# Kernel optimization log

Hardware: AMD Instinct MI355X
Metric: run time of the kernel (lower is better)

The kernel has to match this reference:

```python
import jax, jax.numpy as jnp
from jax import lax

D_MODEL = 1024
BATCH = 4
SEQ = 8192
DEPTH = 2

GRID_W = 64
CTX_LEN = 256
N_EVEN = (DEPTH + 1) // 2
N_ODD = DEPTH // 2

HEAD_DIM = 64
ATT_HEADS = D_MODEL // (2 * HEAD_DIM)
KV_HEADS = ATT_HEADS // 4
Q_DIM = ATT_HEADS * HEAD_DIM
KV_DIM = KV_HEADS * HEAD_DIM
ATT_COLS = Q_DIM + 2 * KV_DIM
WINDOW = 128
BLOCK = 128
SPAN = BLOCK + 2 * WINDOW
AXIS_DIM = HEAD_DIM // 2
ROPE_BASE = 10000.0

RWKV_N = 64
RWKV_HEADS = D_MODEL // (2 * RWKV_N)
RWKV_DIM = RWKV_HEADS * RWKV_N
DECAY_LORA = 64
ICLR_LORA = 64
GATE_LORA = 128
RWKV_COLS = 3 * RWKV_DIM + DECAY_LORA + ICLR_LORA + GATE_LORA
RWKV_SPLITS = [RWKV_DIM, 2 * RWKV_DIM, 3 * RWKV_DIM,
               3 * RWKV_DIM + DECAY_LORA, 3 * RWKV_DIM + DECAY_LORA + ICLR_LORA]
IN_COLS = ATT_COLS + RWKV_COLS

FOURIER_GROUPS = 4

D_FF = 4 * D_MODEL
N_MOD = 6
NORM_EPS = 1e-6
GN_EPS = 64e-5
NEG_INF = -1e30


def rmsnorm(z, g):
    zf = z.astype(jnp.float32)
    zf = zf * lax.rsqrt(jnp.mean(zf * zf, axis=-1, keepdims=True) + NORM_EPS)
    return zf.astype(z.dtype) * g


def modulate(h, shift, scale):
    return h * (1 + scale) + shift


def axial_angles(T):
    rows = T // GRID_W
    row = jnp.broadcast_to(jnp.arange(rows, dtype=jnp.float32)[:, None], (rows, GRID_W)).reshape(T)
    col = jnp.broadcast_to(jnp.arange(GRID_W, dtype=jnp.float32)[None, :], (rows, GRID_W)).reshape(T)
    inv = ROPE_BASE ** (-jnp.arange(0, AXIS_DIM, 2, dtype=jnp.float32) / AXIS_DIM)
    return row[:, None] * inv, col[:, None] * inv


def rope_half(x, ang):
    cos = jnp.cos(ang)[None, :, None, :].astype(x.dtype)
    sin = jnp.sin(ang)[None, :, None, :].astype(x.dtype)
    x1, x2 = x[..., :AXIS_DIM // 2], x[..., AXIS_DIM // 2:]
    return jnp.concatenate([x1 * cos - x2 * sin, x1 * sin + x2 * cos], axis=-1)


def axial_rope(x, ang_r, ang_c):
    return jnp.concatenate([rope_half(x[..., :AXIS_DIM], ang_r),
                            rope_half(x[..., AXIS_DIM:], ang_c)], axis=-1)


def window_attention(q, k, v, kc, vc, sink):
    B, T = q.shape[0], q.shape[1]
    C = kc.shape[1]
    G = ATT_HEADS // KV_HEADS
    nb = T // BLOCK
    scale = HEAD_DIM ** -0.5
    qb = jnp.moveaxis(q.reshape(B, nb, BLOCK, KV_HEADS, G, HEAD_DIM), 1, 0)
    pad = ((0, 0), (WINDOW, WINDOW), (0, 0), (0, 0))
    kp = jnp.pad(k, pad)
    vp = jnp.pad(v, pad)
    sink_logit = jnp.broadcast_to(sink.astype(jnp.float32).reshape(1, KV_HEADS, G, 1, 1),
                                  (B, KV_HEADS, G, BLOCK, 1))
    offs_q = jnp.arange(BLOCK)
    offs_k = jnp.arange(SPAN) - WINDOW

    def one_block(args):
        i, qi = args
        start = i * BLOCK
        ki = lax.dynamic_slice_in_dim(kp, start, SPAN, axis=1)
        vi = lax.dynamic_slice_in_dim(vp, start, SPAN, axis=1)
        qpos = start + offs_q
        kpos = start + offs_k
        valid = ((jnp.abs(kpos[None, :] - qpos[:, None]) <= WINDOW)
                 & (kpos >= 0)[None, :] & (kpos < T)[None, :])
        s_loc = jnp.einsum('bqhgd,bkhd->bhgqk', qi, ki).astype(jnp.float32) * scale
        s_loc = jnp.where(valid, s_loc, NEG_INF)
        s_ctx = jnp.einsum('bqhgd,bkhd->bhgqk', qi, kc).astype(jnp.float32) * scale
        p = jax.nn.softmax(jnp.concatenate([s_loc, s_ctx, sink_logit], axis=-1), axis=-1).astype(vi.dtype)
        return (jnp.einsum('bhgqk,bkhd->bqhgd', p[..., :SPAN], vi)
                + jnp.einsum('bhgqk,bkhd->bqhgd', p[..., SPAN:SPAN + C], vc))

    out = lax.map(one_block, (jnp.arange(nb), qb))
    return jnp.moveaxis(out, 0, 1).reshape(B, T, Q_DIM)


def context_attention(qc, kc, vc, sink):
    B, C = qc.shape[0], qc.shape[1]
    G = ATT_HEADS // KV_HEADS
    qg = qc.reshape(B, C, KV_HEADS, G, HEAD_DIM)
    s = jnp.einsum('bqhgd,bkhd->bhgqk', qg, kc).astype(jnp.float32) * HEAD_DIM ** -0.5
    sink_logit = jnp.broadcast_to(sink.astype(jnp.float32).reshape(1, KV_HEADS, G, 1, 1),
                                  (B, KV_HEADS, G, C, 1))
    p = jax.nn.softmax(jnp.concatenate([s, sink_logit], axis=-1), axis=-1)[..., :C].astype(vc.dtype)
    return jnp.einsum('bhgqk,bkhd->bqhgd', p, vc).reshape(B, C, Q_DIM)


def centred_shift(z, mu_prev, mu_next):
    prev = jnp.pad(z, ((0, 0), (1, 0), (0, 0)))[:, :-1]
    nxt = jnp.pad(z, ((0, 0), (0, 1), (0, 0)))[:, 1:]
    return z + mu_prev * (prev - z) + mu_next * (nxt - z)


def rwkv_prep(zb, w0, w2, a0, a2, k_k, k_a):
    zb = zb.astype(jnp.float32)
    B, L = zb.shape[0], zb.shape[1]
    r, k, v, wl, al, gl = jnp.split(zb, RWKV_SPLITS, axis=-1)
    heads = lambda t: t.reshape(B, L, RWKV_HEADS, RWKV_N)
    kk = heads(k * k_k)
    kk = kk * lax.rsqrt(jnp.sum(kk * kk, axis=-1, keepdims=True) + 1e-12)
    dirs = []
    for d in range(2):
        w_log = -jax.nn.softplus(-(w0[d] + jnp.tanh(wl) @ w2[d])) - 0.5
        decay = jnp.exp(-jnp.exp(w_log))
        a = jax.nn.sigmoid(a0[d] + al @ a2[d])
        kd = k * (1 + (a - 1) * k_a)
        dirs.append((heads(decay), heads(kd), heads(a)))
    return heads(r), heads(k), heads(v), kk, dirs, gl


def rwkv_scan(state0, r, decay, k, v, kk, a, reverse):
    def step(S, inp):
        r_t, w_t, k_t, v_t, kk_t, a_t = inp
        s_kk = jnp.einsum('bhvk,bhk->bhv', S, kk_t)
        S = (S * w_t[:, :, None, :]
             - s_kk[..., None] * (kk_t * a_t)[:, :, None, :]
             + v_t[..., None] * k_t[:, :, None, :])
        return S, jnp.einsum('bhvk,bhk->bhv', S, r_t)
    xs = tuple(jnp.moveaxis(t, 1, 0) for t in (r, decay, k, v, kk, a))
    state, ys = lax.scan(step, state0, xs, reverse=reverse)
    return state, jnp.moveaxis(ys, 0, 1)


def rwkv_readout(y, r, k, v, gl, g2, r_k, lnx_g, lnx_b):
    B, L = y.shape[0], y.shape[1]
    mean = jnp.mean(y, axis=-1, keepdims=True)
    var = jnp.mean(jnp.square(y - mean), axis=-1, keepdims=True)
    yn = ((y - mean) * lax.rsqrt(var + GN_EPS)).reshape(B, L, RWKV_DIM) * lnx_g + lnx_b
    bonus = (jnp.sum(r * k * r_k, axis=-1, keepdims=True) * v).reshape(B, L, RWKV_DIM)
    g = jax.nn.sigmoid(gl) @ g2
    return (yn + bonus) * g


def rwkv_mixer(zb, zbc, w0, w2, a0, a2, g2, k_k, k_a, r_k, lnx_g, lnx_b, need_ctx):
    rc, kc, vc, kkc, dirs_c, glc = rwkv_prep(zbc, w0, w2, a0, a2, k_k, k_a)
    r, k, v, kk, dirs, gl = rwkv_prep(zb, w0, w2, a0, a2, k_k, k_a)
    B = zb.shape[0]
    s0 = jnp.zeros((B, RWKV_HEADS, RWKV_N, RWKV_N), jnp.float32)
    y = 0.0
    yc = 0.0
    for d, rev in ((0, False), (1, True)):
        dec_c, kd_c, a_c = dirs_c[d]
        s_ctx, yc_d = rwkv_scan(s0, rc, dec_c, kd_c, vc, kkc, a_c, rev)
        dec, kd, a = dirs[d]
        _, y_d = rwkv_scan(s_ctx, r, dec, kd, v, kk, a, rev)
        y = y + y_d
        yc = yc + yc_d
    out = rwkv_readout(y, r, k, v, gl, g2, r_k, lnx_g, lnx_b)
    out_c = rwkv_readout(yc, rc, kc, vc, glc, g2, r_k, lnx_g, lnx_b) if need_ctx else None
    return out, out_c


def hybrid_ab_mixer(h, hc, w_in, w_out, sink, mu_prev, mu_next, w0, w2, a0, a2, g2,
                    k_k, k_a, r_k, lnx_g, lnx_b, ang_r, ang_c, need_ctx):
    B, T = h.shape[0], h.shape[1]
    C = hc.shape[1]
    z = h @ w_in
    zc = hc @ w_in
    q = axial_rope(z[..., :Q_DIM].reshape(B, T, ATT_HEADS, HEAD_DIM), ang_r, ang_c)
    k = axial_rope(z[..., Q_DIM:Q_DIM + KV_DIM].reshape(B, T, KV_HEADS, HEAD_DIM), ang_r, ang_c)
    v = z[..., Q_DIM + KV_DIM:ATT_COLS].reshape(B, T, KV_HEADS, HEAD_DIM)
    qc = zc[..., :Q_DIM].reshape(B, C, ATT_HEADS, HEAD_DIM)
    kc = zc[..., Q_DIM:Q_DIM + KV_DIM].reshape(B, C, KV_HEADS, HEAD_DIM)
    vc = zc[..., Q_DIM + KV_DIM:ATT_COLS].reshape(B, C, KV_HEADS, HEAD_DIM)
    att = window_attention(q, k, v, kc, vc, sink)
    rw, rwc = rwkv_mixer(centred_shift(z[..., ATT_COLS:], mu_prev, mu_next),
                         centred_shift(zc[..., ATT_COLS:], mu_prev, mu_next),
                         w0, w2, a0, a2, g2, k_k, k_a, r_k, lnx_g, lnx_b, need_ctx)
    out = jnp.concatenate([att, rw.astype(att.dtype)], axis=-1) @ w_out
    if need_ctx:
        att_c = context_attention(qc, kc, vc, sink)
        out_c = jnp.concatenate([att_c, rwc.astype(att_c.dtype)], axis=-1) @ w_out
    else:
        out_c = None
    return out, out_c


def fourier_mixer(h, w_out):
    B, L, D = h.shape
    hg = h.astype(jnp.float32).reshape(B, L, FOURIER_GROUPS, D // FOURIER_GROUPS)
    f = jnp.fft.fft2(hg, axes=(1, 3), norm="ortho").real
    return f.reshape(B, L, D).astype(h.dtype) @ w_out


def channel_mlp(h, w1, w2):
    return jnp.square(jax.nn.relu(h @ w1)) @ w2


def setup_inputs(seed: int = 0) -> dict:
    key = jax.random.key(seed)
    ks = iter(jax.random.split(key, 40))
    nrm = lambda shape, s: jax.random.normal(next(ks), shape, jnp.float32) * s
    uni = lambda shape: jax.random.uniform(next(ks), shape, jnp.float32, 0.0, 0.6)
    D = D_MODEL
    return {
        "x": nrm((BATCH, SEQ, D), 1.0),
        "c": nrm((BATCH, D), 1.0),
        "ctx": nrm((BATCH, CTX_LEN, D), 1.0),
        "c_ctx": nrm((D,), 1.0),
        "ada_w": nrm((DEPTH, D, N_MOD * D), 0.5 * D ** -0.5),
        "ada_b": nrm((DEPTH, N_MOD * D), 0.01),
        "norm1_g": 1.0 + nrm((DEPTH, D), 0.02),
        "norm2_g": 1.0 + nrm((DEPTH, D), 0.02),
        "mix_w_in": nrm((N_EVEN, D, IN_COLS), D ** -0.5),
        "mix_w_out": nrm((N_EVEN, Q_DIM + RWKV_DIM, D), (Q_DIM + RWKV_DIM) ** -0.5),
        "attn_sink": nrm((N_EVEN, ATT_HEADS), 0.5),
        "shift_mu_prev": uni((N_EVEN, RWKV_COLS)),
        "shift_mu_next": uni((N_EVEN, RWKV_COLS)),
        "decay_w0": nrm((N_EVEN, 2, RWKV_DIM), 0.5),
        "decay_w2": nrm((N_EVEN, 2, DECAY_LORA, RWKV_DIM), 0.1),
        "iclr_a0": nrm((N_EVEN, 2, RWKV_DIM), 0.5),
        "iclr_a2": nrm((N_EVEN, 2, ICLR_LORA, RWKV_DIM), 0.1),
        "gate_g2": nrm((N_EVEN, GATE_LORA, RWKV_DIM), GATE_LORA ** -0.5),
        "key_kk": 0.85 + nrm((N_EVEN, RWKV_DIM), 0.05),
        "key_ka": 1.0 + nrm((N_EVEN, RWKV_DIM), 0.05),
        "bonus_rk": nrm((N_EVEN, RWKV_HEADS, RWKV_N), 0.1),
        "lnx_g": 1.0 + nrm((N_EVEN, RWKV_DIM), 0.02),
        "lnx_b": nrm((N_EVEN, RWKV_DIM), 0.01),
        "fourier_w_out": nrm((N_ODD, D, D), D ** -0.5),
        "mlp_w1": nrm((DEPTH, D, D_FF), D ** -0.5),
        "mlp_w2": nrm((DEPTH, D_FF, D), D_FF ** -0.5),
        "final_g": 1.0 + nrm((D,), 0.02),
    }

# ... rest of the reference not shown
```

## Files before the change

kernel.hip:

```cpp
#include <hip/hip_runtime.h>
#include <hip/hip_cooperative_groups.h>
#include <cstdio>
#include <cstdint>
namespace cg = cooperative_groups;
namespace pg8 {
#define PG8_LAS __attribute__((address_space(3)))
typedef unsigned short bf16_t;
typedef short bf16x8 __attribute__((ext_vector_type(8)));
typedef float f32x4 __attribute__((ext_vector_type(4)));
typedef unsigned u32x4 __attribute__((ext_vector_type(4)));
constexpr int BM = 256, BK = 64, HALF = 128, HTB = HALF * BK * 2  , STAGE_BYTES = 8 * HTB, NXCD = 8, WGM = 8;

__host__ __device__ __forceinline__ int lds_byte(int r, int c) { const int st = (r >> 4) * 2 + (c >> 5), rr = r & 15, cc = c & 31, ob = rr * 64 + cc * 2; return st * 1024 + (ob ^ (((ob >> 9) & 1) << 5)); }
__host__ __device__ __forceinline__ void stage_rc(int b, int& R, int& C) { const int st = b / 1024, sb = b % 1024, swz = sb ^ (((sb >> 9) & 1) << 5); R = (st >> 1) * 16 + swz / 64; C = (st & 1) * 32 + (swz % 64) / 2; }
__host__ __device__ __forceinline__ int perm32(int rho) { const int n = rho >> 4, i = rho & 15; return 8 * (i >> 2) + 4 * n + (i & 3); }

struct Unit { int pm, pn; };
struct Gemm { const bf16_t* A; const bf16_t* Bt; int M, N, K; };

struct StaticOrder {
    int nM, nN, nwg, G, c;
    __host__ __device__ void init(int M, int N, int G_, int c_) { nM = M / BM; nN = N / BM; nwg = nM * nN; G = G_; c = c_; }
    __host__ __device__ bool next(int i, Unit& u) const {
        const long L = (long)i * G + c; if (L >= nwg) return false;
// ... 808 lines not shown
    constexpr int IPB = 64 * NCHUNK / 256;
    const int chain = F.vcu / (NCHUNK / IPB), b = chain >> 4, h = (chain >> 1) & 7, d = chain & 1, cfirst = (F.vcu % (NCHUNK / IPB)) * IPB;
    const int lwhich = w >> 2, ltb = (w >> 1) & 1, lcb = w & 1;
    bf16x8 wfrag[4]; float lbias;
    { const int chn = h * 64 + 32 * lcb + r32; const bf16* Bt = (lwhich ? A2T : W2T) + (size_t)(d * 512 + chn) * 64;
#pragma unroll
      for (int ks = 0; ks < 4; ++ks) wfrag[ks] = *(const bf16x8*)(Bt + 16 * ks + 8 * hi);
      lbias = (lwhich ? A_.in[I_IA0] : A_.in[I_DW0])[d * 512 + chn]; }
    const float kkc = A_.in[I_KK][h * 64 + (F.tid & 63)], kac = A_.in[I_KA][h * 64 + (F.tid & 63)];
    v4u pf_l1, pf_l2, pf_r, pf_k, pf_v; float pf_in = 0.f;
    const int ptok = F.tid >> 3, pc16 = F.tid & 7;
#define CHA_PREFETCH(cc) do { const int row_ = ROWOF(64 * (cc) + ptok); \
        pf_l1 = *(const v4u*)(LIN + (size_t)row_ * 128 + pc16 * 8); pf_l2 = *(const v4u*)(LIN + (size_t)row_ * 128 + 64 + pc16 * 8); \
        const bf16* zp_ = ZS + (size_t)row_ * 1536 + h * 64 + pc16 * 8; pf_r = *(const v4u*)zp_; pf_k = *(const v4u*)(zp_ + 512); pf_v = *(const v4u*)(zp_ + 1024); \
        if (F.tid < 64) pf_in = INVN[(size_t)ROWOF(64 * (cc) + F.tid) * 8 + h]; } while (0)
#define CHA_STAGE() do { *(LAS v4u*)(sL1 + ptok * SP + pc16 * 16) = pf_l1; *(LAS v4u*)(sL2 + ptok * SP + pc16 * 16) = pf_l2; \
        *(LAS v4u*)(sR0 + ptok * SP + pc16 * 16) = pf_r; *(LAS v4u*)(sK0 + ptok * SP + pc16 * 16) = pf_k; *(LAS v4u*)(sV0 + ptok * SP + pc16 * 16) = pf_v; \
        if (F.tid < 64) SEG[9 * 64 + F.tid] = pf_in; } while (0)
    __syncthreads();
    CHA_PREFETCH(cfirst); CHA_STAGE();
    CHA_PREFETCH(cfirst + 1);
#pragma unroll 1
    for (int ii = 0; ii < IPB; ++ii) {
        const int c = cfirst + ii, inst = chain * NCHUNK + c;
        const bool latent = c >= CTXL / 64;
        __syncthreads();
        ALOOP(0) { f32x16 acc = {};
#pragma unroll
          for (int ks = 0; ks < 4; ++ks) acc = mfma32(ldA(lwhich ? sL2 : sL1, 32 * ltb, ks, r32, hi), wfrag[ks], acc);
#pragma unroll
          for (int r = 0; r < 16; ++r) { const int tok = 32 * ltb + (r & 3) + 8 * (r >> 2) + 4 * hi; const float x = lbias + acc[r];
              const float sg = __builtin_amdgcn_rcpf(1.f + __expf(-x));
              if (lwhich == 0) LWf[tok * 64 + 32 * lcb + r32] = -0.6065306597126334f * sg; else AAf[tok * 64 + 32 * lcb + r32] = sg; }
        }
        __syncthreads();
        {
            const int ch = F.tid & 63, seg = F.tid >> 6;
            float lw[8], aa[8], rr[8], kx[8], inn[8]; bf16 vraw[8];
#pragma unroll
            for (int e = 0; e < 8; ++e) vraw[e] = *(const LAS bf16*)(sV0 + (8 * seg + e) * SP + ch * 2);
#pragma unroll
            for (int e = 0; e < 8; ++e) { const int tok = 8 * seg + e; lw[e] = LWf[tok * 64 + ch]; aa[e] = AAf[tok * 64 + ch];
                rr[e] = bf1(*(const LAS bf16*)(sR0 + tok * SP + ch * 2)); kx[e] = bf1(*(const LAS bf16*)(sK0 + tok * SP + ch * 2)); inn[e] = SEG[9 * 64 + tok]; }
            float cl[8]; cl[0] = lw[0];
#pragma unroll
            for (int e = 1; e < 8; ++e) cl[e] = cl[e - 1] + lw[e];
            SEG[seg * 64 + ch] = cl[7];
            __syncthreads();
            float pre = 0.f, tot = 0.f;
#pragma unroll
            for (int s = 0; s < 8; ++s) { const float t = SEG[s * 64 + ch]; tot += t; if (s < seg) pre += t; }
            if (seg == 0) SEG[8 * 64 + ch] = tot;
            const float ptot = __expf(tot); float epprev = __expf(pre);
#pragma unroll
            for (int e = 0; e < 8; ++e) {
                const int tok = 8 * seg + e; const float c_ = pre + cl[e];
                const float kk = kx[e] * kkc * inn[e], bb = kk * aa[e], kd = kx[e] * (1.f + (aa[e] - 1.f) * kac);
                const float em = __expf(-c_), ep = __builtin_amdgcn_rcpf(em), ee = ptot * em, e1 = epprev; epprev = ep;
                const int o = tok * SP + ch * 2;
                *(LAS bf16*)(sKKt + o) = (bf16)f2bf(kk * e1); *(LAS bf16*)(sBh + o) = (bf16)f2bf(bb * em); *(LAS bf16*)(sKh + o) = (bf16)f2bf(kd * em); *(LAS bf16*)(sRt + o) = (bf16)f2bf(rr[e] * ep);
                *(LAS bf16*)(sBp + o) = (bf16)f2bf(bb * ee); *(LAS bf16*)(sKp + o) = (bf16)f2bf(kd * ee); *(LAS bf16*)(sVm + o) = vraw[e];
            }
        }
        __syncthreads();
        ALOOP(1)
        if (w < 4) {
            const int rb = (w >> 1) & 1, cb = w & 1;
            f32x16 acc = {};
#pragma unroll
            for (int ks = 0; ks < 4; ++ks) acc = mfma32(ldA(sKKt, 32 * rb, ks, r32, hi), ldA(sBh, 32 * cb, ks, r32, hi), acc);
            const int col = 32 * cb + r32;
#pragma unroll
            for (int r = 0; r < 16; ++r) { const int row = 32 * rb + (r & 3) + 8 * (r >> 2) + 4 * hi; if (!(col < row)) acc[r] = 0.f; }
#pragma unroll
            for (int q4 = 0; q4 < 4; ++q4) *(LAS f32x4*)(AB + col * 68 + 32 * rb + 8 * q4 + 4 * hi) = (f32x4){acc[4 * q4], acc[4 * q4 + 1], acc[4 * q4 + 2], acc[4 * q4 + 3]};
        }
        __syncthreads();
        ALOOP(2) {
            const int gm = 1 + (w >> 2), grb = (w >> 1) & 1, gcb = w & 1;
            f32x16 gacc = {};
            { const LAS unsigned char* GX = (gm == 2) ? sBh : sKKt; const LAS unsigned char* GY = (gm == 1) ? sKh : sRt;
#pragma unroll
              for (int ks = 0; ks < 4; ++ks) gacc = mfma32(ldA(GX, 32 * grb, ks, r32, hi), ldA(GY, 32 * gcb, ks, r32, hi), gacc); }
            const int col = F.tid >> 3, jq = F.tid & 7, blk = col >> 5, cc = col & 31; float t0 = 0.f, t1 = 0.f, t2 = 0.f, t3 = 0.f;
            const LAS float* arow = AB + (32 * blk) * 68 + 32 * blk + 4 * jq;
#pragma unroll
            for (int i = 31; i >= 0; --i) {
                const f32x4 av = *(const LAS f32x4*)(arow + i * 68);
                float p = av[0] * t0 + av[1] * t1 + av[2] * t2 + av[3] * t3; p = sum8(p);
                const float val = (i == cc) ? 1.f : ((i < cc) ? -p : 0.f);
                if (jq == (i >> 2)) { if ((i & 3) == 0) t0 = val; else if ((i & 3) == 1) t1 = val; else if ((i & 3) == 2) t2 = val; else t3 = val; }
            }
            { const int gcol = 32 * gcb + r32;
#pragma unroll
              for (int r = 0; r < 16; ++r) { const int row = 32 * grb + (r & 3) + 8 * (r >> 2) + 4 * hi;
                  const bool keep = (gm == 2) ? (row <= gcol) : (gcol < row); float vl = keep ? gacc[r] : 0.f; if (gm == 1) vl = -vl; gacc[r] = vl; }
              stT((gm == 1) ? sAkN : sBbT, gacc, 32 * grb, 32 * gcb, r32, hi); }
            { LAS unsigned char* tp_ = sT + (32 * blk + 4 * jq) * SP + (32 * blk + cc) * 2;
              *(LAS bf16*)(tp_) = (bf16)f2bf(t0); *(LAS bf16*)(tp_ + SP) = (bf16)f2bf(t1); *(LAS bf16*)(tp_ + 2 * SP) = (bf16)f2bf(t2); *(LAS bf16*)(tp_ + 3 * SP) = (bf16)f2bf(t3); }
            if (F.tid < 64) { const v4u z = {0u, 0u, 0u, 0u}; LAS unsigned char* zp = sT + (32 + (F.tid >> 1)) * SP + (F.tid & 1) * 32; *(LAS v4u*)zp = z; *(LAS v4u*)(zp + 16) = z; }
        }
        __syncthreads();
        if (w == 0) {
            f32x16 x = {};
#pragma unroll
            for (int ks = 0; ks < 2; ++ks) { const LAS float* ap = AB + r32 * 68 + 32 + 16 * ks + 8 * hi; const f32x4 a0 = *(const LAS f32x4*)ap, a1 = *(const LAS f32x4*)(ap + 4);
                v4u aw; aw.x = pk2(a0[0], a0[1]); aw.y = pk2(a0[2], a0[3]); aw.z = pk2(a1[0], a1[1]); aw.w = pk2(a1[2], a1[3]);
                const int i16 = lane & 15, qd = i16 >> 2, pp = i16 & 3, c0 = lane & 16;
                const LAS unsigned char* tp = sT + (32 + 16 * ks + 8 * hi + qd) * SP + (32 + c0 + 4 * pp) * 2;
                x = mfma32(__builtin_bit_cast(bf16x8, aw), cat4(tr_read(tp), tr_read(tp + 4 * SP)), x); }
            stT(sXT, x, 0, 0, r32, hi);
            f32x16 tr = {};
#pragma unroll
            for (int ks = 0; ks < 2; ++ks) tr = mfma32(ldA(sT, 0, ks, r32, hi), ldA(sXT, 0, ks, r32, hi), tr);
#pragma unroll
            for (int r = 0; r < 16; ++r) { const int i = (r & 3) + 8 * (r >> 2) + 4 * hi; *(LAS bf16*)(sT + i * SP + (32 + r32) * 2) = (bf16)f2bf(-tr[r]); }
        }
        __syncthreads();
        ALOOP(3) { const int which = w >> 2, rb = (w >> 1) & 1, cb = w & 1; f32x16 acc = {};
#pragma unroll
          for (int ks = 0; ks < 4; ++ks) acc = mfma32(ldA(sT, 32 * rb, ks, r32, hi), which ? ldT(sBp, 32 * cb, ks, lane) : ldA(sBbT, 32 * cb, ks, r32, hi), acc);
          stT(which ? sHT : sFT, acc, 32 * rb, 32 * cb, r32, hi); }
        __syncthreads();
        if (ii + 1 < IPB) { CHA_STAGE(); if (ii + 2 < IPB) CHA_PREFETCH(c + 2); }
        const size_t ioff = (size_t)(c * 64 + chain) * 4096; const size_t qoff = (size_t)((c - 4) * 64 + chain) * 4096;
        ALOOP(4)
#pragma unroll 1
        for (int q = w; q < 16; q += 8) {
            const int kind = q >> 2, rb = (q >> 1) & 1, cb = q & 1; const int col = 32 * cb + r32;
            if (!latent && (kind == 1 || kind == 3)) continue;
            f32x16 acc = {};
            if (kind == 3) {
#pragma unroll
                for (int ks = 0; ks < 4; ++ks) acc = mfma32(ldA(sKh, 32 * rb, ks, r32, hi), ldA(sRt, 32 * cb, ks, r32, hi), acc);
#pragma unroll
                for (int r = 0; r < 16; ++r) { const int row = 32 * rb + (r & 3) + 8 * (r >> 2) + 4 * hi; if (row > col) acc[r] = 0.f; }
            }
#pragma unroll
            for (int ks = 0; ks < 4; ++ks) {
                const bf16x8 a = (kind < 2) ? ldT(sKKt, 32 * rb, ks, lane) : ldA(sAkN, 32 * rb, ks, r32, hi);
                const bf16x8 bq = (kind == 0 || kind == 2) ? ldA(sHT, 32 * cb, ks, r32, hi) : ldA(sFT, 32 * cb, ks, r32, hi);
                acc = mfma32(a, bq, acc);
            }
            if (kind == 0) {
                const float pc = __expf(SEG[8 * 64 + col]); v2u pq[4];
#pragma unroll
                for (int q4 = 0; q4 < 4; ++q4) { const int r0 = 32 * rb + 8 * q4 + 4 * hi; float o[4];
#pragma unroll
                    for (int e = 0; e < 4; ++e) o[e] = ((r0 + e == col) ? pc : 0.f) - acc[4 * q4 + e];
                    pq[q4] = pk4(o[0], o[1], o[2], o[3]); }
                bf16* dp = MTg + ioff + (size_t)col * 64 + rb * 32;
                *(v4u*)(dp + hi * 8) = (v4u){pq[0].x, pq[0].y, pq[2].x, pq[2].y}; *(v4u*)(dp + (2 + hi) * 8) = (v4u){pq[1].x, pq[1].y, pq[3].x, pq[3].y};
            } else if (kind == 1) {
                v2u pq[4];
#pragma unroll
                for (int q4 = 0; q4 < 4; ++q4) { const int r0 = 32 * rb + 8 * q4 + 4 * hi; const v2u rv = *(const LAS v2u*)(sRt + col * SP + r0 * 2);
                    pq[q4] = pk4(bf_lo(rv.x) - acc[4 * q4], bf_hi(rv.x) - acc[4 * q4 + 1], bf_lo(rv.y) - acc[4 * q4 + 2], bf_hi(rv.y) - acc[4 * q4 + 3]); }
                bf16* dp = QTg + qoff + (size_t)col * 64 + rb * 32;
                *(v4u*)(dp + hi * 8) = (v4u){pq[0].x, pq[0].y, pq[2].x, pq[2].y}; *(v4u*)(dp + (2 + hi) * 8) = (v4u){pq[1].x, pq[1].y, pq[3].x, pq[3].y};
            } else if (kind == 2) {
#pragma unroll
                for (int r = 0; r < 16; ++r) { const int row = 32 * rb + (r & 3) + 8 * (r >> 2) + 4 * hi; acc[r] += bf1(*(const LAS bf16*)(sKp + row * SP + col * 2)); }
                stT(sZT, acc, 32 * rb, 32 * cb, r32, hi);
            } else stT(sWyT, acc, 32 * rb, 32 * cb, r32, hi);
        }
        __syncthreads();
        ALOOP(5) { const int which = w >> 2, rb = (w >> 1) & 1, cb = w & 1; const int col = 32 * cb + r32;
          if (which == 0 || latent) {
            f32x16 acc = {};
#pragma unroll
            for (int ks = 0; ks < 4; ++ks) acc = which ? mfma32(ldT(sVm, 32 * rb, ks, lane), ldA(sWyT, 32 * cb, ks, r32, hi), acc) : mfma32(ldA(sZT, 32 * rb, ks, r32, hi), ldT(sVm, 32 * cb, ks, lane), acc);
            const v2u q0 = pk4(acc[0], acc[1], acc[2], acc[3]), q1 = pk4(acc[4], acc[5], acc[6], acc[7]), q2 = pk4(acc[8], acc[9], acc[10], acc[11]), q3 = pk4(acc[12], acc[13], acc[14], acc[15]);
            if (which) store_rows16(Yg + ((size_t)d * ML + ROWOF(64 * c + col)) * 512 + h * 64 + 32 * rb, q0, q1, q2, q3, hi);
            else { bf16* dp = NNg + ioff + (size_t)col * 64 + 8 * rb;
                *(v4u*)(dp + hi * 16) = (v4u){q0.x, q0.y, q2.x, q2.y}; *(v4u*)(dp + (2 + hi) * 16) = (v4u){q1.x, q1.y, q3.x, q3.y}; }
          } }
    }
}

typedef float f32x4_t __attribute__((ext_vector_type(4)));
__device__ __forceinline__ f32x4_t mfma16(bf16x8 a, bf16x8 b, f32x4_t c) { return __builtin_amdgcn_mfma_f32_16x16x32_bf16(a, b, c, 0, 0, 0); }
__device__ __forceinline__ bf16* ss_ptr(Frame& F, int cl, int chain) { return ((cl < 64) ? (bf16*)(F.ws + WS_SS) : (bf16*)((unsigned char*)F.out + DO_SS)) + (size_t)((cl & 63) * 64 + chain) * 4096; }
__device__ __forceinline__ void st16_asm(void* p, v4u v) { asm volatile("global_store_dwordx4 %0, %1, off\n\ts_nop 1" :: "v"(p), "v"(v) : "memory"); }
struct ChunkOps { v4u m[8]; v4u n[2]; };
__device__ __forceinline__ void chB_load(ChunkOps& o, const bf16* mt, const bf16* nn) {
#pragma unroll
    for (int tn = 0; tn < 4; ++tn) { o.m[2 * tn] = *(const v4u*)(mt + tn * 1024); o.m[2 * tn + 1] = *(const v4u*)(mt + tn * 1024 + 32); }
    o.n[0] = *(const v4u*)nn; o.n[1] = *(const v4u*)(nn + 8);
}
__device__ __forceinline__ void rwkv_chunkB_phase(Frame& F, const Args& A_, int mode = 0) {
    if (F.vcu >= 64) return;
    const int chain = F.vcu, vb = F.wave & 3; const bool comp = F.wave < 4;
    const int l15 = F.lane & 15, g = F.lane >> 4;
    const int lt = F.tid & 255;
    const bf16* mtg = (const bf16*)(F.ws + WS_MT) + (size_t)chain * 4096 + lt * 8;
    const bf16* nng = (const bf16*)(F.ws + WS_NN) + (size_t)chain * 4096 + lt * 8;
    const int ssoff = (16 * vb + l15) * 64 + 8 * g;
    const int wr = lt >> 3, wp = lt & 7; const int woff = wr * 128 + ((wp ^ (wr & 7)) << 4);
    LAS unsigned char* img = F.lds;
    bf16x8 S0 = {}, S1 = {};
    struct R4 { v4u a, b, c, d; };
    R4 r0, r1, r2, r3, r4, r5;
#define B_LD(r, cc) do { r.a = *(const v4u*)(mtg + (size_t)(cc) * 262144); r.b = *(const v4u*)(mtg + (size_t)(cc) * 262144 + 2048); r.c = *(const v4u*)(nng + (size_t)(cc) * 262144); r.d = *(const v4u*)(nng + (size_t)(cc) * 262144 + 2048); } while (0)
#define B_ST(r, cc) do { LAS unsigned char* d_ = img + ((cc) & 1) * 16384 + woff; *(LAS v4u*)d_ = r.a; *(LAS v4u*)(d_ + 4096) = r.b; *(LAS v4u*)(d_ + 8192) = r.c; *(LAS v4u*)(d_ + 12288) = r.d; } while (0)
    if (!comp) { B_LD(r0, 0); B_LD(r1, 1); B_LD(r2, 2); B_LD(r3, 3); B_LD(r4, 4); B_LD(r5, 5); }
    __syncthreads();
    if (!comp) { B_ST(r0, 0); B_LD(r0, 6); }
    __syncthreads();
#define B_ITER(Rn, cc) do { \
        if (!comp) { if ((cc) + 1 < NCHUNK && mode != 2) { B_ST(Rn, (cc) + 1); if ((cc) + 7 < NCHUNK) B_LD(Rn, (cc) + 7); } } \
        else if (mode != 1) { \
            const LAS unsigned char* si_ = img + ((cc) & 1) * 16384; \
            if ((cc) >= 4) { bf16* sp_ = ss_ptr(F, (cc) - 4, chain) + ssoff; *(v4u*)sp_ = __builtin_bit_cast(v4u, S0); *(v4u*)(sp_ + 32) = __builtin_bit_cast(v4u, S1); } \
            const int vr_ = 16 * vb + l15; \
            const v4u n0_ = *(const LAS v4u*)(si_ + 8192 + vr_ * 128 + (((2 * g) ^ (vr_ & 7)) << 4)), n1_ = *(const LAS v4u*)(si_ + 8192 + vr_ * 128 + (((2 * g + 1) ^ (vr_ & 7)) << 4)); \
            f32x4_t dn_[4]; \
            _Pragma("unroll") for (int tn = 0; tn < 4; ++tn) { const int nr_ = 16 * tn + l15; \
                const bf16x8 a0_ = *(const LAS bf16x8*)(si_ + nr_ * 128 + ((g ^ (nr_ & 7)) << 4)), a1_ = *(const LAS bf16x8*)(si_ + nr_ * 128 + (((4 + g) ^ (nr_ & 7)) << 4)); \
                const v4u nq_ = (tn >> 1) ? n1_ : n0_; const unsigned nx_ = (tn & 1) ? nq_.z : nq_.x, ny_ = (tn & 1) ? nq_.w : nq_.y; \
                const f32x4_t ci_ = {bf_lo(nx_), bf_hi(nx_), bf_lo(ny_), bf_hi(ny_)}; \
                dn_[tn] = mfma16(a0_, S0, ci_); dn_[tn] = mfma16(a1_, S1, dn_[tn]); } \
            v4u w0_, w1_; w0_.x = cvtpk(dn_[0][0], dn_[0][1]); w0_.y = cvtpk(dn_[0][2], dn_[0][3]); w0_.z = cvtpk(dn_[1][0], dn_[1][1]); w0_.w = cvtpk(dn_[1][2], dn_[1][3]); \
            w1_.x = cvtpk(dn_[2][0], dn_[2][1]); w1_.y = cvtpk(dn_[2][2], dn_[2][3]); w1_.z = cvtpk(dn_[3][0], dn_[3][1]); w1_.w = cvtpk(dn_[3][2], dn_[3][3]); \
            S0 = __builtin_bit_cast(bf16x8, w0_); S1 = __builtin_bit_cast(bf16x8, w1_); } \
        __syncthreads(); } while (0)
#pragma unroll 1
    for (int c = 0; c < NCHUNK; c += 6) { B_ITER(r1, c); B_ITER(r2, c + 1); B_ITER(r3, c + 2); B_ITER(r4, c + 3); B_ITER(r5, c + 4); B_ITER(r0, c + 5); }
#undef B_LD
#undef B_ST
#undef B_ITER
}
__device__ __forceinline__ void rwkv_chunkC_phase(Frame& F, const Args& A_, bool do_store) {
    const bf16* QTg = (const bf16*)(F.ws + WS_QT); bf16* Yg = (bf16*)((unsigned char*)F.out + DO_Y);
    const int lane = F.lane, r32 = lane & 31, hi = lane >> 5;
    const int gw = F.vcu * NWAVES + F.wave, NGW = F.G * NWAVES;
#pragma unroll 1
    for (int q = gw; q < 64 * (NCHUNK - 4); q += NGW) {
        const int cl = q >> 6, chain = q & 63, c = cl + 4, b = chain >> 4, h = (chain >> 1) & 7, d = chain & 1;
        const bf16* sp = ss_ptr(F, cl, chain); const bf16* qp = QTg + (size_t)q * 4096;
        bf16x8 af[2][4], bq[2][4];
#pragma unroll
        for (int t = 0; t < 2; ++t)
#pragma unroll
            for (int ks = 0; ks < 4; ++ks) { af[t][ks] = *(const bf16x8*)(sp + (size_t)(32 * t + r32) * 64 + 16 * ks + 8 * hi); bq[t][ks] = *(const bf16x8*)(qp + (size_t)(32 * t + r32) * 64 + 16 * ks + 8 * hi); }
#pragma unroll
        for (int ct = 0; ct < 2; ++ct) {
            bf16* yrow = Yg + ((size_t)d * ML + ROWOF(64 * c + 32 * ct + r32)) * 512 + h * 64;
#pragma unroll
            for (int rt = 0; rt < 2; ++rt) {
                f32x16 acc;
                { const v4u w0 = *(const v4u*)(yrow + 32 * rt + (hi ? 8 : 0)), w1 = *(const v4u*)(yrow + 32 * rt + 16 + (hi ? 8 : 0));
                  const v4u u0 = widen2((v2u){w0.x, w0.y}, (v2u){w0.z, w0.w}), u1 = widen2((v2u){w1.x, w1.y}, (v2u){w1.z, w1.w});
                  acc[0] = bf_lo(u0.x); acc[1] = bf_hi(u0.x); acc[2] = bf_lo(u0.y); acc[3] = bf_hi(u0.y); acc[4] = bf_lo(u0.z); acc[5] = bf_hi(u0.z); acc[6] = bf_lo(u0.w); acc[7] = bf_hi(u0.w);
                  acc[8] = bf_lo(u1.x); acc[9] = bf_hi(u1.x); acc[10] = bf_lo(u1.y); acc[11] = bf_hi(u1.y); acc[12] = bf_lo(u1.z); acc[13] = bf_hi(u1.z); acc[14] = bf_lo(u1.w); acc[15] = bf_hi(u1.w); }
#pragma unroll
                for (int ks = 0; ks < 4; ++ks) acc = mfma32(af[rt][ks], bq[ct][ks], acc);
                if (do_store) store_rows16(yrow + 32 * rt, pk4(acc[0], acc[1], acc[2], acc[3]), pk4(acc[4], acc[5], acc[6], acc[7]), pk4(acc[8], acc[9], acc[10], acc[11]), pk4(acc[12], acc[13], acc[14], acc[15]), hi);
                else asm volatile("" :: "v"(acc));
            }
        }
    }
}

__device__ __forceinline__ void rwkv_readout_phase(Frame& F, const Args& A_) {
    const bf16* ZS = (const bf16*)(F.ws + WS_ZS); const bf16* Y0 = (const bf16*)((unsigned char*)F.out + DO_Y); const bf16* Y1 = Y0 + (size_t)ML * 512;
    const bf16* GG = (const bf16*)((unsigned char*)F.out + DO_G); bf16* O = (bf16*)(F.ws + WS_ATTRW);
    const int gw = F.vcu * NWAVES + F.wave, NGW = F.G * NWAVES, ch = F.lane * 8;
    float rk[8], lg[8], lb[8];
#pragma unroll
    for (int e = 0; e < 8; ++e) { rk[e] = A_.in[I_RK][ch + e]; lg[e] = A_.in[I_LNG][ch + e]; lb[e] = A_.in[I_LNB][ch + e]; }
    for (int row = gw; row < ML; row += NGW) {
        const v4u y0 = *(const v4u*)(Y0 + (size_t)row * 512 + ch), y1 = *(const v4u*)(Y1 + (size_t)row * 512 + ch);
        const v4u rr = *(const v4u*)(ZS + (size_t)row * 1536 + ch), kk = *(const v4u*)(ZS + (size_t)row * 1536 + 512 + ch), vv = *(const v4u*)(ZS + (size_t)row * 1536 + 1024 + ch);
        const v4u gg = *(const v4u*)(GG + (size_t)row * 512 + ch);
        float y[8], s = 0.f, bs = 0.f;
// ... 150 lines not shown
#pragma unroll
                    for (int q4 = 0; q4 < 4; ++q4) *(LAS v2u*)(tp + (8 * q4 + 4 * hi) * 2) = pk4(a2[t][ct][4 * q4], a2[t][ct][4 * q4 + 1], a2[t][ct][4 * q4 + 2], a2[t][ct][4 * q4 + 3]); }
        }
        __syncthreads();
        if (more) FA_ST();
        f32x16 acc[4] = {};
#pragma unroll 2
        for (int ks = 0; ks < 8; ++ks) {
            const int part = ks >> 2, kb = (16 * ks) & 63;
            const LAS unsigned char* tb = T + (kb + 8 * hi + qd) * TP + (part * 256 + cw + c0 + 4 * pp) * 2;
            const bf16x8 af = cat4(tr_read(tb), tr_read(tb + 4 * TP));
#pragma unroll
            for (int t = 0; t < 4; ++t) acc[t] = mfma32(af, *(const LAS bf16x8*)(WL + (32 * t + r32) * WP + (16 * ks + 8 * hi) * 2), acc[t]);
        }
        __syncthreads();
#pragma unroll
        for (int t = 0; t < 2; ++t) { const int l1p = 32 * t + r32; const int ti = (fix * l1p) & 8191; const float cs = tw[2 * ti], sn = tw[2 * ti + 1];
            LAS unsigned char* op = T + l1p * TP + cw * 2;
#pragma unroll
            for (int q4 = 0; q4 < 4; ++q4) { float re[4], im[4];
#pragma unroll
                for (int e = 0; e < 4; ++e) { const float a = acc[t][4 * q4 + e], bq = acc[t + 2][4 * q4 + e]; re[e] = a * cs + bq * sn; im[e] = bq * cs - a * sn; }
                *(LAS v2u*)(op + (8 * q4 + 4 * hi) * 2) = pk4(re[0], re[1], re[2], re[3]); *(LAS v2u*)(op + 512 + (8 * q4 + 4 * hi) * 2) = pk4(im[0], im[1], im[2], im[3]); } }
        __syncthreads();
#pragma unroll
        for (int i = 0; i < 8; ++i) { const int it = F.tid + 512 * i; const int row = it >> 6, c16 = it & 63;
            *(v4u*)(Out + ((size_t)((b * 64 + row) * 4 + g) * 128 + fix) * 512 + c16 * 8) = *(const LAS v4u*)(T + row * TP + c16 * 16); }
    }
#undef FA_LD
#undef FA_ST
}

__global__ void __launch_bounds__(NWAVES * 64, 2) skel_fwd(Args A_) {
    extern __shared__ __attribute__((aligned(16))) unsigned char lds[];
    Frame F;
    F.lds = (LAS unsigned char*)lds;
    F.tid = threadIdx.x; F.lane = F.tid & 63; F.wave = __builtin_amdgcn_readfirstlane(F.tid >> 6);
    F.G = gridDim.x; { const int bx = blockIdx.x; F.vcu = (F.G % 8 == 0) ? (bx % 8) * (F.G / 8) + bx / 8 : bx; }
    F.ws = A_.ws; F.out = A_.out;
    cg::grid_group grid = cg::this_grid();
    { volatile LAS unsigned* misc = (volatile LAS unsigned*)(F.lds + MISC_OFF); if (F.tid < 16) misc[F.tid] = 0u; }
    __syncthreads();
    XcdBarrier bar = xcd_barrier_post((unsigned*)(F.ws + WS_BAR), (volatile LAS unsigned*)(F.lds + MISC_OFF));
#ifndef USE_CG
#define GSYNC() xcd_barrier(bar)
#else
#define GSYNC() grid.sync()
#endif
    const int lo = A_.ph_lo, hi = A_.ph_hi;
#ifndef PHMASK
#define PHMASK 0x7ffff
#endif
#define IN(k) (((PHMASK >> (k)) & 1) && lo <= (k) && (k) < hi)
#define SEAM(k) do { if (IN(k) && IN((k) + 1)) { if ((k) == 0) grid.sync(); else GSYNC(); } } while (0)
#ifndef REPMASK
#define REPMASK 0
#endif
#ifndef REPS
#define REPS 2
#endif
#define NREP(k) (((REPMASK >> (k)) & 1) ? REPS : 1)
#define PH(k) if (IN(k)) for (int rep_ = 0; rep_ < NREP(k); ++rep_, (rep_ < NREP(k) ? GSYNC() : (void)0))
#define LASTREP(k) (rep_ == NREP(k) - 1)
    const float* zero_gate = (const float*)(F.ws + WS_ZERO);
    const float* mod0 = (const float*)(F.ws + WS_MOD); const float* mod1 = mod0 + 5 * 6144;
    bf16* XN = (bf16*)(F.ws + WS_XN); bf16* XR = (bf16*)(F.ws + WS_XR);

    PH(0) { p0_prologue(F, A_); } SEAM(0);
    PH(1) { norm_phase(F, A_.in[I_X], A_.in[I_CTX], MALL, A_.in[I_N1G], mod0, 0, XN); } SEAM(1);
    PH(2) {
        pg8::Gemm g{XN, (const bf16*)(F.ws + WS_WIN), MALL, INCOLS, DM}; pg8::StaticOrder S; S.init(MALL, INCOLS, F.G, (int)blockIdx.x);
        pg8::EpiInProj E{(bf16*)(F.ws + WS_QKV), (bf16*)(F.ws + WS_ZR), (const float*)(F.ws + WS_ROPE)};
        pg8::gemm_phase<pg8::EpiInProj, pg8::StaticOrder, true, true>(F.lds, g, S, E);
    } SEAM(2);
    PH(3) { rwkv_prep_phase(F, A_); } SEAM(3);
    PH(4) { rwkv_chunkA_phase(F, A_); } if (IN(4)) GSYNC();
#ifndef TM
#define TM 0
#endif
#if TM == 3
    for (int i_ = 0; i_ < 20; ++i_) GSYNC();
#endif
#if TM == 4
    if (IN(4)) { if (F.vcu >= 64) attn_phase(F, A_, F.vcu - 64, F.G - 64); GSYNC(); }
#endif
#if TM == 6 || TM == 7
    if (IN(4)) { if (F.vcu < 64) rwkv_chunkB_phase(F, A_, TM - 5); GSYNC(); }
#endif
#if TM == 5
    if (IN(4)) { if (F.vcu < 64) rwkv_chunkB_phase(F, A_); GSYNC(); }
#endif
#if TM == 1
    if (IN(4)) { if (F.vcu < 64) rwkv_chunkB_phase(F, A_); else attn_phase(F, A_, F.vcu - 64, F.G - 64); GSYNC(); }
#endif
    if (IN(4)) { if (F.vcu < 64) rwkv_chunkB_phase(F, A_); else attn_phase(F, A_, F.vcu - 64, F.G - 64); GSYNC(); }
#if TM == 2
    if (IN(4)) { rwkv_chunkC_phase(F, A_, A_.ph_lo == 12345); GSYNC(); }
#endif
    if (IN(4)) { rwkv_chunkC_phase(F, A_, true); } SEAM(4);
    PH(5) { rwkv_readout_phase(F, A_); } SEAM(5);
    PH(6) {
        pg8::Gemm g{(const bf16*)(F.ws + WS_ATTRW), (const bf16*)(F.ws + WS_WOUT), ML, DM, DM}; pg8::StaticOrder S; S.init(ML, DM, F.G, (int)blockIdx.x);
        pg8::EpiResidualT<false, false, true> E{A_.in[I_X], XR, mod0 + 2048, 6144};
        pg8::gemm_phase<pg8::EpiResidualT<false, false, true>, pg8::StaticOrder, true, true>(F.lds, g, S, E);
    } SEAM(6);
    PH(7) { norm_bf16_phase(F, XR, A_.in[I_N2G], mod0, 3072, XN); } SEAM(7);
    PH(8) {
        pg8::Gemm g{XN, (const bf16*)(F.ws + WS_W1), ML, FF, DM}; pg8::StaticOrder S; S.init(ML, FF, F.G, (int)blockIdx.x);
        pg8::EpiStore<2> E{(bf16*)(F.ws + WS_H), FF};
        pg8::gemm_phase<pg8::EpiStore<2>, pg8::StaticOrder, true, true>(F.lds, g, S, E);
    } SEAM(8);
    PH(9) {
        pg8::Gemm g{(const bf16*)(F.ws + WS_H), (const bf16*)(F.ws + WS_W2), ML, DM, FF}; pg8::StaticOrder S; S.init(ML, DM, F.G, (int)blockIdx.x);
        pg8::EpiResidualT<false, true, true> E{XR, XR, LASTREP(9) ? mod0 + 5120 : zero_gate, LASTREP(9) ? 6144 : 0};
        pg8::gemm_phase<pg8::EpiResidualT<false, true, true>, pg8::StaticOrder, true, true>(F.lds, g, S, E);
    } SEAM(9);
    PH(10) { norm_bf16_phase(F, XR, A_.in[I_N1G] + DM, mod1, 0, XN); } SEAM(10);
    PH(12) { fft_passA_fused_phase(F); } SEAM(12);
    PH(13) { fft_col_phase<false>(F, LASTREP(13)); } SEAM(13);
    PH(14) {
        pg8::Gemm g{(const bf16*)(F.ws + WS_F1), (const bf16*)(F.ws + WS_WF), ML, DM, DM}; pg8::StaticOrder S; S.init(ML, DM, F.G, (int)blockIdx.x);
        pg8::EpiResidualT<true, true, true> E{XR, XR, LASTREP(14) ? mod1 + 2048 : zero_gate, LASTREP(14) ? 6144 : 0};
        pg8::gemm_phase<pg8::EpiResidualT<true, true, true>, pg8::StaticOrder, true, true>(F.lds, g, S, E);
    } SEAM(14);
    PH(15) { norm_bf16_phase(F, XR, A_.in[I_N2G] + DM, mod1, 3072, XN); } SEAM(15);
    PH(16) {
        pg8::Gemm g{XN, (const bf16*)(F.ws + WS_W1) + (size_t)DM * FF, ML, FF, DM}; pg8::StaticOrder S; S.init(ML, FF, F.G, (int)blockIdx.x);
        pg8::EpiStore<2> E{(bf16*)(F.ws + WS_H), FF};
        pg8::gemm_phase<pg8::EpiStore<2>, pg8::StaticOrder, true, true>(F.lds, g, S, E);
    } SEAM(16);
    PH(17) {
        pg8::Gemm g{(const bf16*)(F.ws + WS_H), (const bf16*)(F.ws + WS_W2) + (size_t)DM * FF, ML, DM, FF}; pg8::StaticOrder S; S.init(ML, DM, F.G, (int)blockIdx.x);
        pg8::EpiResidualT<false, true, true> E{XR, XR, LASTREP(17) ? mod1 + 5120 : zero_gate, LASTREP(17) ? 6144 : 0};
        pg8::gemm_phase<pg8::EpiResidualT<false, true, true>, pg8::StaticOrder, true, true>(F.lds, g, S, E);
    } SEAM(17);
    PH(18) { final_norm_bf16_phase(F, XR, F.out, A_.in[I_FING]); }
#undef IN
#undef SEAM
}

extern "C" void kernel_launch(void* const* d_in, const int* in_sizes, int n_in, void* d_out, int out_size, void* d_ws, size_t ws_size, hipStream_t stream) {
    static int grid = 0;
    if (grid == 0) {
        if (n_in != 27 || out_size != ML * DM || ws_size < WS_END) { fprintf(stderr, "kernel_launch: unexpected shapes: n_in %d out %d ws %zu\n", n_in, out_size, ws_size); grid = -1; return; }
        int dev = 0, cus = 0, per_cu = 0;
        (void)hipGetDevice(&dev); (void)hipDeviceGetAttribute(&cus, hipDeviceAttributeMultiprocessorCount, dev);
        (void)hipFuncSetAttribute((const void*)skel_fwd, hipFuncAttributeMaxDynamicSharedMemorySize, LDS_BYTES);
        (void)hipOccupancyMaxActiveBlocksPerMultiprocessor(&per_cu, (const void*)skel_fwd, NWAVES * 64, LDS_BYTES);
        (void)hipGetLastError();
        if (per_cu < 1) { fprintf(stderr, "kernel_launch: occupancy query reports %d\n", per_cu); }
        grid = cus;
    }
    if (grid < 0) return;
    if (hipMemsetAsync((char*)d_ws + WS_BAR, 0, 16384, stream) != hipSuccess) { fprintf(stderr, "kernel_launch: memset failed\n"); return; }
    Args a{};
    for (int i = 0; i < 27; ++i) a.in[i] = (const float*)d_in[i];
    a.out = (float*)d_out; a.ws = (unsigned char*)d_ws;
    if (MK_N_LAUNCHES == 1) {
        a.ph_lo = 0; a.ph_hi = N_PHASES;
        void* kargs[] = {&a};
        hipError_t e = hipLaunchCooperativeKernel((const void*)skel_fwd, dim3(grid), dim3(NWAVES * 64), kargs, LDS_BYTES, stream);
        if (e != hipSuccess) fprintf(stderr, "cooperative launch failed: %s (grid %d)\n", hipGetErrorString(e), grid);
    } else {
        for (int p = 0; p < N_PHASES; ++p) { a.ph_lo = p; a.ph_hi = p + 1; hipLaunchKernelGGL(skel_fwd, dim3(grid), dim3(NWAVES * 64), LDS_BYTES, stream, a); }
    }
}
```

Before: 2.390 ms.

## Split RWKV triangular inverse into 16-blocks and interleave chunkB CUs across XCDs

The per-chunk triangular solve now runs forward substitution on 16x16 diagonal blocks instead of 32x32. Each 32-block is then completed with a small MFMA-based off-diagonal fixup, which shortens the serial dependency chain. The RWKV chunkB chains are also spread across the grid as 8 of every 32 virtual CUs, instead of the first 64. This spreads the sequential-scan work over more XCDs and caches, and attention takes the remaining 24 of every 32. The assignment assumes the grid size is a multiple of 32 with eight groups, and the extra fixup stage adds a sync.

```diff
diff --git a/kernel.hip b/kernel.hip
--- a/kernel.hip
+++ b/kernel.hip
@@ -914,23 +914,39 @@
             { const LAS unsigned char* GX = (gm == 2) ? sBh : sKKt; const LAS unsigned char* GY = (gm == 1) ? sKh : sRt;
 #pragma unroll
               for (int ks = 0; ks < 4; ++ks) gacc = mfma32(ldA(GX, 32 * grb, ks, r32, hi), ldA(GY, 32 * gcb, ks, r32, hi), gacc); }
-            const int col = F.tid >> 3, jq = F.tid & 7, blk = col >> 5, cc = col & 31; float t0 = 0.f, t1 = 0.f, t2 = 0.f, t3 = 0.f;
-            const LAS float* arow = AB + (32 * blk) * 68 + 32 * blk + 4 * jq;
-#pragma unroll
-            for (int i = 31; i >= 0; --i) {
-                const f32x4 av = *(const LAS f32x4*)(arow + i * 68);
-                float p = av[0] * t0 + av[1] * t1 + av[2] * t2 + av[3] * t3; p = sum8(p);
+            const int col = F.tid >> 3, jq = F.tid & 7, blk = col >> 4, cc = col & 15; float t0 = 0.f, t1 = 0.f;
+            const LAS float* arow = AB + (16 * blk) * 68 + 16 * blk + 2 * jq;
+#pragma unroll
+            for (int i = 15; i >= 0; --i) {
+                const f32x2c av = *(const LAS f32x2c*)(arow + i * 68);
+                float p = av[0] * t0 + av[1] * t1; p = sum8(p);
                 const float val = (i == cc) ? 1.f : ((i < cc) ? -p : 0.f);
-                if (jq == (i >> 2)) { if ((i & 3) == 0) t0 = val; else if ((i & 3) == 1) t1 = val; else if ((i & 3) == 2) t2 = val; else t3 = val; }
+                if (jq == (i >> 1)) { if ((i & 1) == 0) t0 = val; else t1 = val; }
             }
             { const int gcol = 32 * gcb + r32;
 #pragma unroll
               for (int r = 0; r < 16; ++r) { const int row = 32 * grb + (r & 3) + 8 * (r >> 2) + 4 * hi;
                   const bool keep = (gm == 2) ? (row <= gcol) : (gcol < row); float vl = keep ? gacc[r] : 0.f; if (gm == 1) vl = -vl; gacc[r] = vl; }
               stT((gm == 1) ? sAkN : sBbT, gacc, 32 * grb, 32 * gcb, r32, hi); }
-            { LAS unsigned char* tp_ = sT + (32 * blk + 4 * jq) * SP + (32 * blk + cc) * 2;
-              *(LAS bf16*)(tp_) = (bf16)f2bf(t0); *(LAS bf16*)(tp_ + SP) = (bf16)f2bf(t1); *(LAS bf16*)(tp_ + 2 * SP) = (bf16)f2bf(t2); *(LAS bf16*)(tp_ + 3 * SP) = (bf16)f2bf(t3); }
+            { LAS unsigned char* tp_ = sT + (16 * blk + 2 * jq) * SP + (16 * blk + cc) * 2;
+              *(LAS bf16*)(tp_) = (bf16)f2bf(t0); *(LAS bf16*)(tp_ + SP) = (bf16)f2bf(t1); }
             if (F.tid < 64) { const v4u z = {0u, 0u, 0u, 0u}; LAS unsigned char* zp = sT + (32 + (F.tid >> 1)) * SP + (F.tid & 1) * 32; *(LAS v4u*)zp = z; *(LAS v4u*)(zp + 16) = z; }
+            else if (F.tid < 96) { const v4u z = {0u, 0u, 0u, 0u}; const int q_ = (F.tid - 64) >> 4, r_ = (F.tid - 64) & 15; LAS unsigned char* zp = sT + (32 * q_ + 16 + r_) * SP + (32 * q_) * 2; *(LAS v4u*)zp = z; *(LAS v4u*)(zp + 16) = z; }
+        }
+        __syncthreads();
+        if (w < 2) {
+            const int o = 32 * w;
+            const LAS float* ap = AB + (o + r32) * 68 + o + 16 + 8 * hi; const f32x4 a0 = *(const LAS f32x4*)ap, a1 = *(const LAS f32x4*)(ap + 4);
+            v4u aw; aw.x = pk2(a0[0], a0[1]); aw.y = pk2(a0[2], a0[3]); aw.z = pk2(a1[0], a1[1]); aw.w = pk2(a1[2], a1[3]);
+            const int i16 = lane & 15, qd = i16 >> 2, pp = i16 & 3, c0 = lane & 16;
+            const LAS unsigned char* tp = sT + (o + 16 + 8 * hi + qd) * SP + (o + 16 + c0 + 4 * pp) * 2;
+            f32x16 x = {}; x = mfma32(__builtin_bit_cast(bf16x8, aw), cat4(tr_read(tp), tr_read(tp + 4 * SP)), x);
+            stT(sXT, x, 0, o, r32, hi);
+            f32x16 tr = {}; tr = mfma32(*(const LAS bf16x8*)(sT + (o + r32) * SP + (o + 8 * hi) * 2), *(const LAS bf16x8*)(sXT + (o + r32) * SP + (8 * hi) * 2), tr);
+            if (r32 < 16) {
+#pragma unroll
+                for (int r = 0; r < 8; ++r) { const int i = (r & 3) + 8 * (r >> 2) + 4 * hi; *(LAS bf16*)(sT + (o + i) * SP + (o + 16 + r32) * 2) = (bf16)f2bf(-tr[r]); }
+            }
         }
         __syncthreads();
         if (w == 0) {
@@ -1021,8 +1037,8 @@
     o.n[0] = *(const v4u*)nn; o.n[1] = *(const v4u*)(nn + 8);
 }
 __device__ __forceinline__ void rwkv_chunkB_phase(Frame& F, const Args& A_, int mode = 0) {
-    if (F.vcu >= 64) return;
-    const int chain = F.vcu, vb = F.wave & 3; const bool comp = F.wave < 4;
+    if ((F.vcu & 31) >= 8) return;
+    const int chain = (F.vcu >> 5) * 8 + (F.vcu & 31), vb = F.wave & 3; const bool comp = F.wave < 4;
     const int l15 = F.lane & 15, g = F.lane >> 4;
     const int lt = F.tid & 255;
     const bf16* mtg = (const bf16*)(F.ws + WS_MT) + (size_t)chain * 4096 + lt * 8;
@@ -1339,18 +1355,18 @@
     for (int i_ = 0; i_ < 20; ++i_) GSYNC();
 #endif
 #if TM == 4
-    if (IN(4)) { if (F.vcu >= 64) attn_phase(F, A_, F.vcu - 64, F.G - 64); GSYNC(); }
+    if (IN(4)) { if ((F.vcu & 31) >= 8) attn_phase(F, A_, (F.vcu >> 5) * 24 + (F.vcu & 31) - 8, (F.G >> 5) * 24); GSYNC(); }
 #endif
 #if TM == 6 || TM == 7
-    if (IN(4)) { if (F.vcu < 64) rwkv_chunkB_phase(F, A_, TM - 5); GSYNC(); }
+    if (IN(4)) { if ((F.vcu & 31) < 8) rwkv_chunkB_phase(F, A_, TM - 5); GSYNC(); }
 #endif
 #if TM == 5
-    if (IN(4)) { if (F.vcu < 64) rwkv_chunkB_phase(F, A_); GSYNC(); }
+    if (IN(4)) { if ((F.vcu & 31) < 8) rwkv_chunkB_phase(F, A_); GSYNC(); }
 #endif
 #if TM == 1
-    if (IN(4)) { if (F.vcu < 64) rwkv_chunkB_phase(F, A_); else attn_phase(F, A_, F.vcu - 64, F.G - 64); GSYNC(); }
-#endif
-    if (IN(4)) { if (F.vcu < 64) rwkv_chunkB_phase(F, A_); else attn_phase(F, A_, F.vcu - 64, F.G - 64); GSYNC(); }
+    if (IN(4)) { if ((F.vcu & 31) < 8) rwkv_chunkB_phase(F, A_); else attn_phase(F, A_, (F.vcu >> 5) * 24 + (F.vcu & 31) - 8, (F.G >> 5) * 24); GSYNC(); }
+#endif
+    if (IN(4)) { if ((F.vcu & 31) < 8) rwkv_chunkB_phase(F, A_); else attn_phase(F, A_, (F.vcu >> 5) * 24 + (F.vcu & 31) - 8, (F.G >> 5) * 24); GSYNC(); }
 #if TM == 2
     if (IN(4)) { rwkv_chunkC_phase(F, A_, A_.ph_lo == 12345); GSYNC(); }
 #endif
```

After: 2.370 ms. Within noise of the previous version (-0.9%).
